# Kernel tuning notes

Measured on AMD Instinct MI355X. Metric: run time of the kernel, lower is better.

Reference implementation:

```python
"""One inference step of a hybrid decoder layer stack (Hymba-style parallel head groups: S5 diagonal SSM + Griffin RG-LRU) inside a Conformer-style macaron pair of half-step SwiGLU FFNs.

Inputs:
  x_prompt        (BATCH, SEQ, D_MODEL)            new prompt sequences, positions 0..SEQ-1
  x_sample        (DEC_BATCH, DEC_SEQ, D_MODEL)    new tokens at positions PAST_LEN..PAST_LEN+DEC_SEQ-1
  state_s5_re     (DEPTH, DEC_BATCH, S5_GROUPS, S5_STATE)  real part of S5 complex state
  state_s5_im     (DEPTH, DEC_BATCH, S5_GROUPS, S5_STATE)  imaginary part of S5 complex state
  state_lru_h     (DEPTH, DEC_BATCH, D_LRU)                RG-LRU hidden state
  state_lru_conv  (DEPTH, DEC_BATCH, CONV_W-1, D_LRU)      last CONV_W-1 conv input rows
  weights (leading DEPTH axis).
Output tuple:
  (y_prompt (BATCH,SEQ,D_MODEL), y_sample (DEC_BATCH,DEC_SEQ,D_MODEL),
   p_s5_re, p_s5_im (DEPTH,BATCH,S5_GROUPS,S5_STATE), p_lru_h (DEPTH,BATCH,D_LRU), p_lru_conv (DEPTH,BATCH,CONV_W-1,D_LRU),
   s_s5_re, s_s5_im (DEPTH,DEC_BATCH,S5_GROUPS,S5_STATE), s_lru_h (DEPTH,DEC_BATCH,D_LRU), s_lru_conv (DEPTH,DEC_BATCH,CONV_W-1,D_LRU))
"""
import math
import jax, jax.numpy as jnp
from jax import lax

D_MODEL = 2048
BATCH = 4
SEQ = 2048
DEPTH = 1
DEC_BATCH = 128
DEC_SEQ = 1

D_S5 = D_MODEL // 2
S5_GROUP = 16
S5_GROUPS = D_S5 // S5_GROUP
S5_STATE = 64
D_LRU = D_MODEL // 2
LRU_HEADS = 16
LRU_HEAD_DIM = D_LRU // LRU_HEADS
CONV_W = 4
LRU_C = 8.0
D_IN = D_S5 + 2 * D_LRU
D_MIX = D_S5 + D_LRU
D_FF = 11 * D_MODEL // 4
EPS = 1e-6


def _rmsnorm(x, g):
    xf = x.astype(jnp.float32)
    y = xf * lax.rsqrt(jnp.mean(xf * xf, axis=-1, keepdims=True) + EPS)
    return (y * g.astype(jnp.float32)).astype(x.dtype)


def _swiglu(x, w1, w3, w2):
    return (jax.nn.silu(x @ w1) * (x @ w3)) @ w2


def _linear_scan(a, b):
    def comb(e1, e2):
        a1, b1 = e1
        a2, b2 = e2
        return a2 * a1, a2 * b1 + b2
    return lax.associative_scan(comb, (a, b), axis=0)


def _s5(u, h0, lam_re, lam_im, log_dt, b_re, b_im, c_re, c_im, d_skip, w_glu, b_glu):
    f32 = jnp.float32
    bsz, L, _ = u.shape
    uf = u.astype(f32)
    lam = lax.complex(lam_re.astype(f32), lam_im.astype(f32))
    dt = jnp.exp(log_dt.astype(f32))[:, None]
    lam_bar = jnp.exp(lam * dt)
    b_mat = lax.complex(b_re.astype(f32), b_im.astype(f32))
    b_bar = ((lam_bar - 1.0) / lam)[..., None] * b_mat
    ug = uf.reshape(bsz, L, S5_GROUPS, S5_GROUP).transpose(1, 0, 2, 3)
    bu = jnp.einsum('lbgc,gpc->lbgp', ug.astype(jnp.complex64), b_bar)
    a = jnp.broadcast_to(lam_bar, (L, 1) + lam_bar.shape)
    a_cum, h = _linear_scan(a, bu)
    h = h + a_cum * h0[None]
    c_mat = lax.complex(c_re.astype(f32), c_im.astype(f32))
    y = jnp.real(jnp.einsum('lbgp,gcp->lbgc', h, c_mat))
    y = y.transpose(1, 0, 2, 3).reshape(bsz, L, D_S5) + d_skip.astype(f32) * uf
    g = jax.nn.gelu(y).astype(u.dtype)
    out = g * jax.nn.sigmoid(g @ w_glu + b_glu)
    return out, h[-1]


def _rglru(x, gate, conv_buf, h0, conv_w, conv_b, w_a, b_a, w_x, b_x, lam_l):
    f32 = jnp.float32
    bsz, L, _ = x.shape
    xp = jnp.concatenate([conv_buf.astype(x.dtype), x], axis=1)
    xc = conv_b + sum(xp[:, k:k + L] * conv_w[k] for k in range(CONV_W))
    new_buf = xp[:, L:]
    xh = xc.reshape(bsz, L, LRU_HEADS, LRU_HEAD_DIM)
    r = jax.nn.sigmoid(jnp.einsum('blhi,hij->blhj', xh, w_a).reshape(bsz, L, D_LRU) + b_a)
    i = jax.nn.sigmoid(jnp.einsum('blhi,hij->blhj', xh, w_x).reshape(bsz, L, D_LRU) + b_x)
    log_a = -LRU_C * r.astype(f32) * jax.nn.softplus(-lam_l.astype(f32))
    a = jnp.exp(log_a)
    bx = jnp.sqrt(-jnp.expm1(2.0 * log_a)) * (i.astype(f32) * xc.astype(f32))
    a_cum, h = _linear_scan(a.transpose(1, 0, 2), bx.transpose(1, 0, 2))
    h = h + a_cum * h0.astype(f32)[None]
    y = h.transpose(1, 0, 2).astype(x.dtype) * jax.nn.gelu(gate)
    return y, h[-1], new_buf


def _layer(x, s5_h0, lru_h0, conv_buf,
           g_ffn1, w1_a, w3_a, w2_a, g_mix, w_in,
           lam_re, lam_im, log_dt, b_re, b_im, c_re, c_im, d_skip, w_glu, b_glu,
           conv_w, conv_b, w_a, b_a, w_x, b_x, lam_l,
           g_out_s5, g_out_lru, w_out, g_ffn2, w1_b, w3_b, w2_b):
    x = x + 0.5 * _swiglu(_rmsnorm(x, g_ffn1), w1_a, w3_a, w2_a)
    xn = _rmsnorm(x, g_mix)
    proj = xn @ w_in
    u_s5 = proj[..., :D_S5]
    x_lru = proj[..., D_S5:D_S5 + D_LRU]
    gate = proj[..., D_S5 + D_LRU:]
    s5_out, s5_h = _s5(u_s5, s5_h0, lam_re, lam_im, log_dt, b_re, b_im, c_re, c_im, d_skip, w_glu, b_glu)
    lru_out, lru_h, new_buf = _rglru(x_lru, gate, conv_buf, lru_h0, conv_w, conv_b, w_a, b_a, w_x, b_x, lam_l)
    merged = jnp.concatenate([_rmsnorm(s5_out, g_out_s5), _rmsnorm(lru_out, g_out_lru)], axis=-1)
    x = x + merged @ w_out
    x = x + 0.5 * _swiglu(_rmsnorm(x, g_ffn2), w1_b, w3_b, w2_b)
    return x, s5_h, lru_h, new_buf


def setup_inputs(seed: int = 0) -> dict:
    key = jax.random.key(seed)
    ks = jax.random.split(key, 40)
    f32 = jnp.float32
    nrm = lambda k, shape, s: jax.random.normal(k, shape, f32) * s
    gain = lambda k, shape: 1.0 + 0.01 * jax.random.normal(k, shape, f32)
    n = jnp.arange(S5_STATE, dtype=f32)
    a0 = jax.random.uniform(ks[30], (DEPTH, D_LRU), f32, 0.9, 0.999)
    sig = a0 ** (1.0 / LRU_C)
    return {
        "x_prompt": nrm(ks[0], (BATCH, SEQ, D_MODEL), 1.0),
        "x_sample": nrm(ks[1], (DEC_BATCH, DEC_SEQ, D_MODEL), 1.0),
        "state_s5_re": nrm(ks[2], (DEPTH, DEC_BATCH, S5_GROUPS, S5_STATE), 0.1),
        "state_s5_im": nrm(ks[3], (DEPTH, DEC_BATCH, S5_GROUPS, S5_STATE), 0.1),
        "state_lru_h": nrm(ks[4], (DEPTH, DEC_BATCH, D_LRU), 0.5),
        "state_lru_conv": nrm(ks[5], (DEPTH, DEC_BATCH, CONV_W - 1, D_LRU), 1.0),
        "g_ffn1": gain(ks[6], (DEPTH, D_MODEL)),
        "w1_a": nrm(ks[7], (DEPTH, D_MODEL, D_FF), D_MODEL ** -0.5),
        "w3_a": nrm(ks[8], (DEPTH, D_MODEL, D_FF), D_MODEL ** -0.5),
        "w2_a": nrm(ks[9], (DEPTH, D_FF, D_MODEL), D_FF ** -0.5),
        "g_mix": gain(ks[10], (DEPTH, D_MODEL)),
        "w_in": nrm(ks[11], (DEPTH, D_MODEL, D_IN), D_MODEL ** -0.5),
        "lam_re": -0.5 + nrm(ks[12], (DEPTH, S5_GROUPS, S5_STATE), 0.01),
        "lam_im": math.pi * n + nrm(ks[13], (DEPTH, S5_GROUPS, S5_STATE), 0.01),
        "log_dt": jax.random.uniform(ks[14], (DEPTH, S5_GROUPS), f32, math.log(1e-3), math.log(1e-1)),
        "b_re": nrm(ks[15], (DEPTH, S5_GROUPS, S5_STATE, S5_GROUP), (2 * S5_GROUP) ** -0.5),
        "b_im": nrm(ks[16], (DEPTH, S5_GROUPS, S5_STATE, S5_GROUP), (2 * S5_GROUP) ** -0.5),
        "c_re": nrm(ks[17], (DEPTH, S5_GROUPS, S5_GROUP, S5_STATE), (2 * S5_STATE) ** -0.5),
        "c_im": nrm(ks[18], (DEPTH, S5_GROUPS, S5_GROUP, S5_STATE), (2 * S5_STATE) ** -0.5),
        "d_skip": nrm(ks[19], (DEPTH, D_S5), 1.0),
        "w_glu": nrm(ks[20], (DEPTH, D_S5, D_S5), D_S5 ** -0.5),
        "b_glu": nrm(ks[21], (DEPTH, D_S5), 0.01),
        "conv_w": nrm(ks[22], (DEPTH, CONV_W, D_LRU), CONV_W ** -0.5),
        "conv_b": nrm(ks[23], (DEPTH, D_LRU), 0.01),
        "w_a": nrm(ks[24], (DEPTH, LRU_HEADS, LRU_HEAD_DIM, LRU_HEAD_DIM), LRU_HEAD_DIM ** -0.5),
        "b_a": nrm(ks[25], (DEPTH, D_LRU), 0.01),
        "w_x": nrm(ks[26], (DEPTH, LRU_HEADS, LRU_HEAD_DIM, LRU_HEAD_DIM), LRU_HEAD_DIM ** -0.5),
        "b_x": nrm(ks[27], (DEPTH, D_LRU), 0.01),
        "lam_l": jnp.log(sig) - jnp.log1p(-sig),
        "g_out_s5": gain(ks[28], (DEPTH, D_S5)),
        "g_out_lru": gain(ks[29], (DEPTH, D_LRU)),
        "w_out": nrm(ks[31], (DEPTH, D_MIX, D_MODEL), D_MIX ** -0.5),
        "g_ffn2": gain(ks[32], (DEPTH, D_MODEL)),
        "w1_b": nrm(ks[33], (DEPTH, D_MODEL, D_FF), D_MODEL ** -0.5),
        "w3_b": nrm(ks[34], (DEPTH, D_MODEL, D_FF), D_MODEL ** -0.5),
        "w2_b": nrm(ks[35], (DEPTH, D_FF, D_MODEL), D_FF ** -0.5),
        "g_final": gain(ks[36], (D_MODEL,)),
    }


def reference(x_prompt, x_sample, state_s5_re, state_s5_im, state_lru_h, state_lru_conv,
              g_ffn1, w1_a, w3_a, w2_a, g_mix, w_in,
              lam_re, lam_im, log_dt, b_re, b_im, c_re, c_im, d_skip, w_glu, b_glu,
              conv_w, conv_b, w_a, b_a, w_x, b_x, lam_l,
              g_out_s5, g_out_lru, w_out, g_ffn2, w1_b, w3_b, w2_b, g_final):
    f32 = jnp.float32

    def run(x, s5_re0, s5_im0, lru0, conv0):
        s5_re_new, s5_im_new, lru_new, conv_new = [], [], [], []
        for l in range(DEPTH):
            h0 = lax.complex(s5_re0[l].astype(f32), s5_im0[l].astype(f32))
            x, s5_h, lru_h, buf = _layer(
                x, h0, lru0[l], conv0[l],
                g_ffn1[l], w1_a[l], w3_a[l], w2_a[l], g_mix[l], w_in[l],
                lam_re[l], lam_im[l], log_dt[l], b_re[l], b_im[l], c_re[l], c_im[l], d_skip[l], w_glu[l], b_glu[l],
                conv_w[l], conv_b[l], w_a[l], b_a[l], w_x[l], b_x[l], lam_l[l],
                g_out_s5[l], g_out_lru[l], w_out[l], g_ffn2[l], w1_b[l], w3_b[l], w2_b[l])
            s5_re_new.append(jnp.real(s5_h).astype(s5_re0.dtype))
            s5_im_new.append(jnp.imag(s5_h).astype(s5_im0.dtype))
            lru_new.append(lru_h.astype(lru0.dtype))
            conv_new.append(buf.astype(conv0.dtype))
        y = _rmsnorm(x, g_final)
        return y, jnp.stack(s5_re_new), jnp.stack(s5_im_new), jnp.stack(lru_new), jnp.stack(conv_new)

    bp = x_prompt.shape[0]
    dt_p = x_prompt.dtype
    zeros_s5 = jnp.zeros((DEPTH, bp, S5_GROUPS, S5_STATE), dt_p)
    zeros_lru = jnp.zeros((DEPTH, bp, D_LRU), dt_p)
    zeros_conv = jnp.zeros((DEPTH, bp, CONV_W - 1, D_LRU), dt_p)
    y_prompt, p_s5_re, p_s5_im, p_lru_h, p_lru_conv = run(x_prompt, zeros_s5, zeros_s5, zeros_lru, zeros_conv)
    y_sample, s_s5_re, s_s5_im, s_lru_h, s_lru_conv = run(x_sample, state_s5_re, state_s5_im, state_lru_h, state_lru_conv)
    return (y_prompt, y_sample, p_s5_re, p_s5_im, p_lru_h, p_lru_conv, s_s5_re, s_s5_im, s_lru_h, s_lru_conv)
```

## Files before the change

### kernel.hip

```cpp
#include <hip/hip_runtime.h>
#include <cstdio>
#include <cstdint>

#define LAS __attribute__((address_space(3)))
#define GAS __attribute__((address_space(1)))
typedef unsigned short bf16_t;
typedef short bf16x8 __attribute__((ext_vector_type(8)));
typedef float f32x4 __attribute__((ext_vector_type(4)));
typedef float f32x16 __attribute__((ext_vector_type(16)));
typedef unsigned u32x4 __attribute__((ext_vector_type(4)));
typedef unsigned u32x2 __attribute__((ext_vector_type(2)));

#ifndef MK_N_LAUNCHES
#define MK_N_LAUNCHES 1
#endif

constexpr int D = 2048, FF = 5632, DIN = 3072, DH = 1024;
constexpr int MP = 8192, MS = 128, M = MP + MS, MPAD = 8448;
constexpr int SEQ = 2048, NB = 4, NG = 64, NP = 64, GS = 16;
constexpr float EPS = 1e-6f;
constexpr int NPHASE = 10;
constexpr int NWAVES = 8;

constexpr size_t MiB = 1u << 20;
constexpr size_t WS_CTL = 0, CTL_ZERO_BYTES = 1 * MiB;
constexpr size_t WS_W13A = 1 * MiB, WS_W2A = 45 * MiB, WS_WIN = 67 * MiB, WS_WGLU = 79 * MiB, WS_WOUT = 81 * MiB, WS_W13B = 89 * MiB, WS_W2B = 133 * MiB;
constexpr size_t WS_S5M = 155 * MiB, WS_S5AUX = 171 * MiB;
constexpr size_t WS_XB = 172 * MiB;
constexpr size_t WS_X1 = 205 * MiB;
constexpr size_t WS_H = 271 * MiB;
constexpr size_t WS_U = 271 * MiB, WS_XLRU = WS_U + (size_t)MPAD * DH * 2, WS_GG = WS_XLRU + (size_t)MPAD * DH * 4, WS_MRG = WS_GG + (size_t)MPAD * DH * 2;
constexpr size_t WS_END = 370 * MiB;
static_assert(WS_MRG + (size_t)MPAD * D * 2 <= WS_END && WS_H + (size_t)MPAD * FF * 2 <= WS_END, "ws map");
constexpr int S5M_GROUP_BYTES = 256 * 1024;
constexpr int S5AUX_GROUP_FLOATS = 2304;
constexpr int CW_BAR = 4096;
constexpr size_t CTL_SSQ_BYTE = 262144;

constexpr int RING_BYTES = 131072;
constexpr int LDSCTL_OFF = RING_BYTES, MISC_OFF = LDSCTL_OFF + 320;
constexpr int LDS_BYTES = 147456;

__device__ __forceinline__ unsigned cvt_pk_bf16(float lo, float hi) { unsigned r; asm volatile("v_cvt_pk_bf16_f32 %0, %1, %2" : "=v"(r) : "v"(lo), "v"(hi)); return r; }
__device__ __forceinline__ float bf_lo(unsigned w) { return __uint_as_float(w << 16); }
__device__ __forceinline__ float bf_hi(unsigned w) { return __uint_as_float(w & 0xffff0000u); }
__device__ __forceinline__ float fexp(float x) { return __builtin_amdgcn_exp2f(x * 1.44269504089f); }
__device__ __forceinline__ float fsigmoid(float x) { return __builtin_amdgcn_rcpf(1.0f + fexp(-x)); }
__device__ __forceinline__ float fsilu(float x) { return x * fsigmoid(x); }
__device__ __forceinline__ float fgelu(float x) { return x * fsigmoid(1.5957691216057308f * (x + 0.044715f * x * x * x)); }
__device__ __forceinline__ u32x4 pack8(const f32x4 a, const f32x4 b) { u32x4 w; w.x = cvt_pk_bf16(a[0], a[1]); w.y = cvt_pk_bf16(a[2], a[3]); w.z = cvt_pk_bf16(b[0], b[1]); w.w = cvt_pk_bf16(b[2], b[3]); return w; }
__device__ __forceinline__ float dot4(const f32x4 a) { return (a[0] * a[0] + a[1] * a[1]) + (a[2] * a[2] + a[3] * a[3]); }
__device__ __forceinline__ float wave_sum(float v) {
#pragma unroll
    for (int o = 1; o < 64; o <<= 1) v += __shfl_xor(v, o);
    return v;
}
#define LDS_WAIT() asm volatile("s_waitcnt lgkmcnt(0)" ::: "memory")
#define VM_WAIT() asm volatile("s_waitcnt vmcnt(0)" ::: "memory")

namespace pg8 {
constexpr int BM = 256, BK = 64, HALF = 128, HTB = HALF * BK * 2, STAGE_BYTES = 8 * HTB, NXCD = 8, WGM = 8;
__host__ __device__ __forceinline__ int lds_byte(int r, int c) { const int st = (r >> 4) * 2 + (c >> 5), rr = r & 15, cc = c & 31, ob = rr * 64 + cc * 2; return st * 1024 + (ob ^ (((ob >> 9) & 1) << 5)); }
__host__ __device__ __forceinline__ void stage_rc(int b, int& R, int& C) { const int st = b / 1024, sb = b % 1024, swz = sb ^ (((sb >> 9) & 1) << 5); R = (st >> 1) * 16 + swz / 64; C = (st & 1) * 32 + (swz % 64) / 2; }
__host__ __device__ __forceinline__ int perm32(int rho) { const int n = rho >> 4, i = rho & 15; return 8 * (i >> 2) + 4 * n + (i & 3); }

struct Unit { int pm, pn, kt0, nkt; };
struct Gemm { const bf16_t* A; const bf16_t* Bt; int lda, ldb; };

struct StaticOrder {
    int nM, nN, nwg, G, c, nkt;
    __device__ void init(int nM_, int nN_, int nkt_, int G_, int c_) { nM = nM_; nN = nN_; nwg = nM * nN; G = G_; c = c_; nkt = nkt_; }
    __device__ bool next(int i, Unit& u) const {
        const long L = (long)i * G + c; if (L >= nwg) return false;
        int wgid = (int)L; { const int q = nwg / NXCD, r = nwg % NXCD, xcd = wgid % NXCD, off = wgid / NXCD; wgid = (xcd < r ? xcd * (q + 1) : r * (q + 1) + (xcd - r) * q) + off; }
        const int nig = WGM * nN, gid = wgid / nig, fm = gid * WGM, gsz = (nM - fm) < WGM ? (nM - fm) : WGM;
        u.pm = fm + ((wgid % nig) % gsz); u.pn = (wgid % nig) / gsz; u.kt0 = 0; u.nkt = nkt; return true;
    }
};

template <class Epi, class Sched>
__device__ __forceinline__ void gemm_phase(LAS unsigned char* lds, const Gemm g, const Sched& S, const Epi& E) {
    const int tid = threadIdx.x, wid = __builtin_amdgcn_readfirstlane(tid >> 6), lane = tid & 63, wr = wid >> 2, wc = wid & 3, fr = lane & 15, fq = lane >> 4;
    unsigned voffA[2], voffB[2];
#pragma unroll
    for (int i = 0; i < 2; ++i) { int R, C; stage_rc(tid * 16 + i * 8192, R, C); const int Rb = Epi::PERM ? ((R & ~31) + perm32(R & 31)) : R;
        voffA[i] = (unsigned)(R * g.lda + C) * 2u; voffB[i] = (unsigned)(Rb * g.ldb + C) * 2u; }
    const size_t kstep = (size_t)(BK * 2);
    const size_t hstepA = (size_t)HALF * g.lda * 2, hstepB = (size_t)HALF * g.ldb * 2;
    const size_t tstepA = 2 * hstepA, tstepB = 2 * hstepB;
    const unsigned ldsw = (unsigned)wid * 1024u;
    const int aoff = lds_byte(wr * 64 + fr, fq * 8), boff = lds_byte(wc * 32 + fr, fq * 8);
#define PG8_SA(b, h) (((b) * 2 + (h)) * HTB)
#define PG8_SB(b, h) ((4 + (b) * 2 + (h)) * HTB)
#define PG8_STAGE(bufoff, gbase, voff) do { _Pragma("unroll") for (int _i = 0; _i < 2; ++_i) \
        __builtin_amdgcn_global_load_lds((const unsigned*)((const char*)(gbase) + (voff)[_i]), (LAS unsigned*)(lds + (bufoff) + ldsw + _i * 8192), 16, 0, 0); } while (0)
#define PG8_LDA(dst, b, h) do { _Pragma("unroll") for (int m = 0; m < 4; ++m) _Pragma("unroll") for (int k = 0; k < 2; ++k) dst[m][k] = *(const LAS bf16x8*)(lds + PG8_SA(b, h) + aoff + m * 2048 + k * 1024); } while (0)
#define PG8_LDB(dst, b, h) do { _Pragma("unroll") for (int n = 0; n < 2; ++n) _Pragma("unroll") for (int k = 0; k < 2; ++k) dst[n][k] = *(const LAS bf16x8*)(lds + PG8_SB(b, h) + boff + n * 2048 + k * 1024); } while (0)
#define PG8_MMA(ai, bj, At, Bt) do { __builtin_amdgcn_s_setprio(1); _Pragma("unroll") for (int m = 0; m < 4; ++m) _Pragma("unroll") for (int n = 0; n < 2; ++n) _Pragma("unroll") for (int k = 0; k < 2; ++k) \
        acc[ai][bj][m][n] = __builtin_amdgcn_mfma_f32_16x16x32_bf16(Bt[n][k], At[m][k], acc[ai][bj][m][n], 0, 0, 0); __builtin_amdgcn_s_setprio(0); } while (0)
#define PG8_WAIT_V(n) asm volatile("s_waitcnt vmcnt(" #n ")" ::: "memory")
#define PG8_WAIT_L(n) asm volatile("s_waitcnt lgkmcnt(" #n ")" ::: "memory")
#define PG8_BAR __builtin_amdgcn_s_barrier()
#define PG8_SCHED __builtin_amdgcn_sched_barrier(0)
    Unit cur, nxt; int ui = 0;
    if (!S.next(0, cur)) return;
    f32x4 acc[2][2][4][2];
#pragma unroll
    for (int a = 0; a < 2; ++a)
#pragma unroll
// ... 28 lines not shown
            PG8_LDB(B0, 1, 0); PG8_LDB(B1, 1, 1); PG8_SCHED; PG8_LDA(At, 1, 0); PG8_STAGE(PG8_SA(0, 1), a2 + hstepA, voffA);
            PG8_WAIT_V(8); PG8_WAIT_L(0); PG8_BAR; PG8_MMA(0, 0, At, B0); PG8_MMA(0, 1, At, B1); PG8_BAR; PG8_SCHED;
            PG8_LDA(At, 1, 1); PG8_STAGE(PG8_SB(1, 0), b3, voffB); PG8_STAGE(PG8_SB(1, 1), b3 + hstepB, voffB); PG8_STAGE(PG8_SA(1, 0), a3, voffA);
            PG8_WAIT_V(8); PG8_WAIT_L(0); PG8_BAR; PG8_MMA(1, 0, At, B0); PG8_MMA(1, 1, At, B1); PG8_BAR; PG8_SCHED;
        }
        if (wr == 0) PG8_BAR;
        E(acc, cur, wr, wc, fr, fq);
        if (!has_next) break;
#pragma unroll
        for (int a = 0; a < 2; ++a)
#pragma unroll
            for (int b = 0; b < 2; ++b)
#pragma unroll
                for (int m = 0; m < 4; ++m)
#pragma unroll
                    for (int n = 0; n < 2; ++n) acc[a][b][m][n] = (f32x4){0.f, 0.f, 0.f, 0.f};
        cur = nxt; cA = nA; cB = nB; ++ui;
        if (wr == 1) PG8_BAR;
    }
    PG8_WAIT_V(0);
    PG8_BAR;
#undef PG8_SA
#undef PG8_SB
#undef PG8_STAGE
#undef PG8_LDA
#undef PG8_LDB
#undef PG8_MMA
#undef PG8_WAIT_V
#undef PG8_WAIT_L
#undef PG8_BAR
#undef PG8_SCHED
}

typedef f32x4 Acc[2][2][4][2];

struct EpiSwiGLU {
    static constexpr bool PERM = true, HAS_MID = false; static constexpr int MID_T = -1;
    bf16_t* O; const float* ssq;
    __device__ __forceinline__ void mid(Acc&, const Unit&, int, int, int, int) const {}
    __device__ __forceinline__ void operator()(const Acc& acc, const Unit& u, int wr, int wc, int fr, int fq) const {
        int row0 = u.pm * BM + wr * 64 + fr, colh = u.pn * 128 + wc * 32 + 8 * fq; asm volatile("" : "+v"(row0), "+v"(colh));
#pragma unroll
        for (int ai = 0; ai < 2; ++ai)
#pragma unroll
            for (int m = 0; m < 4; ++m) {
                const int row = row0 + ai * HALF + m * 16;
                const float r = rsqrtf(ssq[row] * (1.0f / D) + EPS);
                f32x4 h0, h1;
#pragma unroll
                for (int j = 0; j < 4; ++j) { h0[j] = fsilu(acc[ai][0][m][0][j] * r) * (acc[ai][1][m][0][j] * r); h1[j] = fsilu(acc[ai][0][m][1][j] * r) * (acc[ai][1][m][1][j] * r); }
                *(u32x4*)(O + (size_t)row * FF + colh) = pack8(h0, h1);
            }
    }
};
struct EpiResid {
    static constexpr bool PERM = true, HAS_MID = false; static constexpr int MID_T = -1;
    const float* xp; const float* xs; float* X1; bf16_t* XB; float* ssq;
    __device__ __forceinline__ void mid(Acc&, const Unit&, int, int, int, int) const {}
    __device__ __forceinline__ void operator()(const Acc& acc, const Unit& u, int wr, int wc, int fr, int fq) const {
        int row0 = u.pm * BM + wr * 64 + fr, col0 = u.pn * BM + wc * 32 + 8 * fq; asm volatile("" : "+v"(row0), "+v"(col0));
#pragma unroll
        for (int ai = 0; ai < 2; ++ai)
#pragma unroll
            for (int m = 0; m < 4; ++m) {
                const int row = row0 + ai * HALF + m * 16;
                const float* xr = row < MP ? xp + (size_t)row * D : (row < M ? xs + (size_t)(row - MP) * D : nullptr);
                float s = 0.f;
#pragma unroll
                for (int bj = 0; bj < 2; ++bj) {
                    const int c = col0 + bj * HALF;
                    f32x4 r0 = (f32x4){0.f, 0.f, 0.f, 0.f}, r1 = r0;
                    if (xr) { r0 = *(const f32x4*)(xr + c); r1 = *(const f32x4*)(xr + c + 4); }
                    const f32x4 v0 = r0 + 0.5f * acc[ai][bj][m][0], v1 = r1 + 0.5f * acc[ai][bj][m][1];
                    *(f32x4*)(X1 + (size_t)row * D + c) = v0; *(f32x4*)(X1 + (size_t)row * D + c + 4) = v1;
                    *(u32x4*)(XB + (size_t)row * D + c) = pack8(v0, v1);
                    s += dot4(v0) + dot4(v1);
                }
                s += __shfl_xor(s, 16); s += __shfl_xor(s, 32);
                if (fq == 0) atomicAdd(ssq + row, s);
            }
    }
};
struct EpiProj {
    static constexpr bool PERM = true, HAS_MID = false; static constexpr int MID_T = -1;
    bf16_t* U; float* XL; bf16_t* GG; const float* ssq;
    __device__ __forceinline__ void mid(Acc&, const Unit&, int, int, int, int) const {}
    __device__ __forceinline__ void operator()(const Acc& acc, const Unit& u, int wr, int wc, int fr, int fq) const {
        int row0 = u.pm * BM + wr * 64 + fr, col0 = (u.pn & 3) * BM + wc * 32 + 8 * fq; const int seg = u.pn >> 2; asm volatile("" : "+v"(row0), "+v"(col0));
#pragma unroll
        for (int ai = 0; ai < 2; ++ai)
#pragma unroll
            for (int m = 0; m < 4; ++m) {
                const int row = row0 + ai * HALF + m * 16;
                const float r = rsqrtf(ssq[row] * (1.0f / D) + EPS);
#pragma unroll
                for (int bj = 0; bj < 2; ++bj) {
                    const size_t o = (size_t)row * DH + col0 + bj * HALF;
                    f32x4 v0 = acc[ai][bj][m][0] * r, v1 = acc[ai][bj][m][1] * r;
                    if (seg == 0) { *(u32x4*)(U + o) = pack8(v0, v1); }
                    else if (seg == 1) { *(f32x4*)(XL + o) = v0; *(f32x4*)(XL + o + 4) = v1; }
                    else {
#pragma unroll
                        for (int j = 0; j < 4; ++j) { v0[j] = fgelu(v0[j]); v1[j] = fgelu(v1[j]); }
                        *(u32x4*)(GG + o) = pack8(v0, v1);
                    }
// ... 2 lines not shown
    }
};
struct EpiGlu {
    static constexpr bool PERM = true, HAS_MID = false; static constexpr int MID_T = -1;
    const bf16_t* GS; const float* bias; bf16_t* MRG; float* ssq;
    __device__ __forceinline__ void mid(Acc&, const Unit&, int, int, int, int) const {}
    __device__ __forceinline__ void operator()(const Acc& acc, const Unit& u, int wr, int wc, int fr, int fq) const {
        int row0 = u.pm * BM + wr * 64 + fr, col0 = u.pn * BM + wc * 32 + 8 * fq; asm volatile("" : "+v"(row0), "+v"(col0));
#pragma unroll
        for (int ai = 0; ai < 2; ++ai)
#pragma unroll
            for (int m = 0; m < 4; ++m) {
                const int row = row0 + ai * HALF + m * 16;
                float s = 0.f;
#pragma unroll
                for (int bj = 0; bj < 2; ++bj) {
                    const int c = col0 + bj * HALF;
                    const u32x4 gw = *(const u32x4*)(GS + (size_t)row * DH + c);
                    const f32x4 b0 = *(const f32x4*)(bias + c), b1 = *(const f32x4*)(bias + c + 4);
                    const f32x4 g0 = (f32x4){bf_lo(gw.x), bf_hi(gw.x), bf_lo(gw.y), bf_hi(gw.y)}, g1 = (f32x4){bf_lo(gw.z), bf_hi(gw.z), bf_lo(gw.w), bf_hi(gw.w)};
                    f32x4 v0, v1;
#pragma unroll
                    for (int j = 0; j < 4; ++j) { v0[j] = g0[j] * fsigmoid(acc[ai][bj][m][0][j] + b0[j]); v1[j] = g1[j] * fsigmoid(acc[ai][bj][m][1][j] + b1[j]); }
                    *(u32x4*)(MRG + (size_t)row * D + c) = pack8(v0, v1);
                    s += dot4(v0) + dot4(v1);
                }
                s += __shfl_xor(s, 16); s += __shfl_xor(s, 32);
                if (fq == 0) atomicAdd(ssq + row, s);
            }
    }
};
struct EpiOut {
    static constexpr bool PERM = true, HAS_MID = true; static constexpr int MID_T = 16;
    const float* ssq_s5; const float* ssq_lru; float* X1; bf16_t* XB; float* ssq;
    __device__ __forceinline__ void mid(Acc& acc, const Unit& u, int wr, int wc, int fr, int fq) const {
        int row0 = u.pm * BM + wr * 64 + fr; asm volatile("" : "+v"(row0));
#pragma unroll
        for (int ai = 0; ai < 2; ++ai)
#pragma unroll
            for (int m = 0; m < 4; ++m) {
                const int row = row0 + ai * HALF + m * 16;
                const float f = rsqrtf(ssq_s5[row] * (1.0f / DH) + EPS) * sqrtf(ssq_lru[row] * (1.0f / DH) + EPS);
#pragma unroll
                for (int bj = 0; bj < 2; ++bj)
#pragma unroll
                    for (int n = 0; n < 2; ++n) acc[ai][bj][m][n] = acc[ai][bj][m][n] * f;
            }
    }
    __device__ __forceinline__ void operator()(const Acc& acc, const Unit& u, int wr, int wc, int fr, int fq) const {
        int row0 = u.pm * BM + wr * 64 + fr, col0 = u.pn * BM + wc * 32 + 8 * fq; asm volatile("" : "+v"(row0), "+v"(col0));
#pragma unroll
        for (int ai = 0; ai < 2; ++ai)
#pragma unroll
            for (int m = 0; m < 4; ++m) {
                const int row = row0 + ai * HALF + m * 16;
                const float r = rsqrtf(ssq_lru[row] * (1.0f / DH) + EPS);
                float s = 0.f;
#pragma unroll
                for (int bj = 0; bj < 2; ++bj) {
                    float* p = X1 + (size_t)row * D + col0 + bj * HALF;
                    const f32x4 v0 = *(const f32x4*)p + r * acc[ai][bj][m][0], v1 = *(const f32x4*)(p + 4) + r * acc[ai][bj][m][1];
                    *(f32x4*)p = v0; *(f32x4*)(p + 4) = v1;
                    *(u32x4*)(XB + (size_t)row * D + col0 + bj * HALF) = pack8(v0, v1);
                    s += dot4(v0) + dot4(v1);
                }
                s += __shfl_xor(s, 16); s += __shfl_xor(s, 32);
                if (fq == 0) atomicAdd(ssq + row, s);
            }
    }
};
struct EpiFinal {
    static constexpr bool PERM = true, HAS_MID = false; static constexpr int MID_T = -1;
    const float* X1; float* out; float* ssq;
    __device__ __forceinline__ void mid(Acc&, const Unit&, int, int, int, int) const {}
    __device__ __forceinline__ void operator()(const Acc& acc, const Unit& u, int wr, int wc, int fr, int fq) const {
        int row0 = u.pm * BM + wr * 64 + fr, col0 = u.pn * BM + wc * 32 + 8 * fq; asm volatile("" : "+v"(row0), "+v"(col0));
#pragma unroll
        for (int ai = 0; ai < 2; ++ai)
#pragma unroll
            for (int m = 0; m < 4; ++m) {
                const int row = row0 + ai * HALF + m * 16;
                float s = 0.f;
                if (row < M) {
#pragma unroll
                    for (int bj = 0; bj < 2; ++bj) {
                        const size_t o = (size_t)row * D + col0 + bj * HALF;
                        const f32x4 v0 = *(const f32x4*)(X1 + o) + 0.5f * acc[ai][bj][m][0], v1 = *(const f32x4*)(X1 + o + 4) + 0.5f * acc[ai][bj][m][1];
                        *(f32x4*)(out + o) = v0; *(f32x4*)(out + o + 4) = v1;
                        s += dot4(v0) + dot4(v1);
                    }
                }
                s += __shfl_xor(s, 16); s += __shfl_xor(s, 32);
                if (fq == 0 && row < M) atomicAdd(ssq + row, s);
            }
    }
};
}

#define XB_TMO      128
#define XB_XCNT(j)  (256  + 64 * (j))
#define XB_XSUB(j)  (1280 + 64 * (j))
#define XB_XGEN(j)  (2304 + 64 * (j))
#define XB_TOP      3328
#define XB_TOPGEN   3392
#define XCD_BAR_WORDS 3456
#define XB_SPIN_CAP (1u << 18)
__device__ __forceinline__ unsigned xb_ld(unsigned* p)              { return __hip_atomic_load(p, __ATOMIC_RELAXED, __HIP_MEMORY_SCOPE_AGENT); }
__device__ __forceinline__ unsigned xb_add(unsigned* p, unsigned v) { return __hip_atomic_fetch_add(p, v, __ATOMIC_RELAXED, __HIP_MEMORY_SCOPE_AGENT); }
__device__ __forceinline__ unsigned xb_xcc_id() { return (unsigned)__builtin_amdgcn_s_getreg((3 << 11) | 20) & 0xFu; }
#define XB_SPIN(cond, bar) do { unsigned _sp = 0; while (cond) { __builtin_amdgcn_s_sleep(1); \
    if ((++_sp & 255u) == 0u) { if (xb_ld(&(bar)[XB_TMO])) break; if (_sp > XB_SPIN_CAP) { atomicAdd(&(bar)[XB_TMO], 1u); break; } } } } while (0)
struct XcdBarrier { unsigned* bar; unsigned x; volatile LAS unsigned* st; };
__device__ __forceinline__ XcdBarrier xcd_barrier_post(unsigned* bar, volatile LAS unsigned* st) {
    XcdBarrier b; b.bar = bar; b.x = xb_xcc_id(); b.st = st;
    if (threadIdx.x == 0) (void)xb_add(&bar[XB_XCNT(b.x)], 1u);
    return b;
}
__device__ __forceinline__ void xcd_barrier_complete(unsigned* bar, unsigned x, unsigned& nloc, unsigned& nx) {
    const unsigned G = gridDim.x * gridDim.y * gridDim.z;
    unsigned sum, cnt, mine, sp = 0u;
    for (;;) {
        sum = 0u; cnt = 0u; mine = 0u;
#pragma unroll
        for (unsigned j = 0; j < 16; ++j) { const unsigned c = xb_ld(&bar[XB_XCNT(j)]); sum += c; cnt += (c > 0u) ? 1u : 0u; mine = (j == x) ? c : mine; }
        if (sum == G) break;
        __builtin_amdgcn_s_sleep(1);
// ... 406 lines not shown
                if (half == 0) atomicAdd(ssq_lru + row, s);
            }
        }
    }
    if (!sample) {
        if (wave == 0 && lane < 16) a.out[O_PLRUH + (size_t)b * DH + ch0 + lane] = hcar;
        if (wave == 1 && lane < 48) { const int k = lane >> 4, n = lane & 15;
            a.out[O_PLRUC + ((size_t)b * 3 + k) * DH + ch0 + n] = XL[(size_t)(b * SEQ + SEQ - 3 + k) * DH + ch0 + n]; }
    }
    __syncthreads();
}

__global__ void __launch_bounds__(NWAVES * 64, 2) hymba_fwd(Args args) {
    extern __shared__ __attribute__((aligned(16))) unsigned char lds_raw[];
    LAS unsigned char* lds = (LAS unsigned char*)lds_raw;
    volatile LAS unsigned* MISC = (volatile LAS unsigned*)(lds + MISC_OFF);
    const int tid = threadIdx.x, lane = tid & 63, wave = __builtin_amdgcn_readfirstlane(tid >> 6);
    const int G = gridDim.x, bx = blockIdx.x;
    const int vcu = (G % 8 == 0) ? (bx % 8) * (G / 8) + bx / 8 : bx;
    unsigned char* ws = args.ws;
    unsigned* ctl = (unsigned*)(ws + WS_CTL);
    for (int u = tid; u < (LDS_BYTES - LDSCTL_OFF) / 4; u += NWAVES * 64) ((LAS unsigned*)(lds + LDSCTL_OFF))[u] = 0u;
    __syncthreads();
    XcdBarrier bar; bar.bar = ctl + CW_BAR; bar.x = 0; bar.st = nullptr;
    if (MK_N_LAUNCHES == 1) bar = xcd_barrier_post(ctl + CW_BAR, MISC + 8);
#define GRID_BAR() do { if (MK_N_LAUNCHES == 1) xcd_barrier(bar); } while (0)
    const int lo = args.ph_lo, hi = args.ph_hi;
#define IN(k) (lo <= (k) && (k) < hi)
#define BOTH(k) (IN(k) && IN((k) + 1))
    float* ssq = (float*)(ws + WS_CTL + CTL_SSQ_BYTE);
    float *ssq0 = ssq, *ssq1 = ssq + MPAD, *ssq_s5 = ssq + 2 * MPAD, *ssq_lru = ssq + 3 * MPAD, *ssq2 = ssq + 4 * MPAD, *ssq3 = ssq + 5 * MPAD;
    bf16_t* XB = (bf16_t*)(ws + WS_XB); float* X1 = (float*)(ws + WS_X1); bf16_t* HID = (bf16_t*)(ws + WS_H);
    bf16_t* U = (bf16_t*)(ws + WS_U); float* XL = (float*)(ws + WS_XLRU); bf16_t* GG = (bf16_t*)(ws + WS_GG); bf16_t* MRG = (bf16_t*)(ws + WS_MRG);
    constexpr int NM = MPAD / 256;

    if (IN(0)) { p0_prologue(args, lds, vcu, G, tid, lane, wave); if (BOTH(0)) GRID_BAR(); }
    if (IN(1)) {
        pg8::Gemm g{XB, (const bf16_t*)(ws + WS_W13A), D, D}; pg8::StaticOrder S; S.init(NM, 2 * FF / 256, D / 64, G, bx);
        pg8::EpiSwiGLU E{HID, ssq0};
        pg8::gemm_phase(lds, g, S, E);
        if (BOTH(1)) GRID_BAR();
    }
    if (IN(2)) {
        pg8::Gemm g{HID, (const bf16_t*)(ws + WS_W2A), FF, FF}; pg8::StaticOrder S; S.init(NM, D / 256, FF / 64, G, bx);
        pg8::EpiResid E{args.in[I_XP], args.in[I_XS], X1, XB, ssq1};
        pg8::gemm_phase(lds, g, S, E);
        if (BOTH(2)) GRID_BAR();
    }
    if (IN(3)) {
        pg8::Gemm g{XB, (const bf16_t*)(ws + WS_WIN), D, D}; pg8::StaticOrder S; S.init(NM, DIN / 256, D / 64, G, bx);
        pg8::EpiProj E{U, XL, GG, ssq1};
        pg8::gemm_phase(lds, g, S, E);
        if (BOTH(3)) GRID_BAR();
    }
    if (IN(4)) {
        { bf16_t* GS5 = XB; const int gw = bx * NWAVES + wave, NGW = G * NWAVES;
          for (int m = M + gw; m < MPAD; m += NGW) {
              ((u32x4*)(GS5 + (size_t)m * DH))[lane] = (u32x4){0u, 0u, 0u, 0u}; ((u32x4*)(GS5 + (size_t)m * DH))[64 + lane] = (u32x4){0u, 0u, 0u, 0u};
              ((u32x4*)(MRG + (size_t)m * D + DH))[lane] = (u32x4){0u, 0u, 0u, 0u}; ((u32x4*)(MRG + (size_t)m * D + DH))[64 + lane] = (u32x4){0u, 0u, 0u, 0u}; } }
        for (int it = bx; it < NB * NG; it += G) { const int b = it >> 6, g = ((it & 7) << 3) | ((it >> 3) & 7); s5_prompt(args, lds, b, g, tid, lane, wave); }
        for (int it = bx * NWAVES + wave; it < MS * NG; it += G * NWAVES) s5_sample(args, it >> 6, it & 63, lane);
        __syncthreads();
        for (int it = bx; it < NB * 64; it += G) lru_item(args, lds, false, it >> 6, (it >> 2) & 15, it & 3, tid, lane, wave);
        for (int it = bx; it < 64; it += G) lru_item(args, lds, true, 0, it >> 2, it & 3, tid, lane, wave);
        if (BOTH(4)) GRID_BAR();
    }
    if (IN(5)) {
        pg8::Gemm g{XB, (const bf16_t*)(ws + WS_WGLU), DH, DH}; pg8::StaticOrder S; S.init(NM, DH / 256, DH / 64, G, bx);
        pg8::EpiGlu E{XB, args.in[I_BGLU], MRG, ssq_s5};
        pg8::gemm_phase(lds, g, S, E);
        if (BOTH(5)) GRID_BAR();
    }
    if (IN(6)) {
        pg8::Gemm g{MRG, (const bf16_t*)(ws + WS_WOUT), D, D}; pg8::StaticOrder S; S.init(NM, D / 256, D / 64, G, bx);
        pg8::EpiOut E{ssq_s5, ssq_lru, X1, XB, ssq2};
        pg8::gemm_phase(lds, g, S, E);
        if (BOTH(6)) GRID_BAR();
    }
    if (IN(7)) {
        pg8::Gemm g{XB, (const bf16_t*)(ws + WS_W13B), D, D}; pg8::StaticOrder S; S.init(NM, 2 * FF / 256, D / 64, G, bx);
        pg8::EpiSwiGLU E{HID, ssq2};
        pg8::gemm_phase(lds, g, S, E);
        if (BOTH(7)) GRID_BAR();
    }
    if (IN(8)) {
        pg8::Gemm g{HID, (const bf16_t*)(ws + WS_W2B), FF, FF}; pg8::StaticOrder S; S.init(NM, D / 256, FF / 64, G, bx);
        pg8::EpiFinal E{X1, args.out, ssq3};
        pg8::gemm_phase(lds, g, S, E);
        if (BOTH(8)) GRID_BAR();
    }
    if (IN(9)) {
        const int gw = bx * NWAVES + wave, NGW = G * NWAVES;
        const f32x4* gf = (const f32x4*)args.in[I_GFINAL] + lane;
        for (int m = gw; m < M; m += NGW) {
            const float r = rsqrtf(ssq3[m] * (1.0f / D) + EPS);
            f32x4* o = (f32x4*)(args.out + (size_t)m * D) + lane;
#pragma unroll
            for (int j = 0; j < 8; ++j) o[64 * j] = o[64 * j] * gf[64 * j] * r;
        }
    }
#undef IN
#undef BOTH
#undef GRID_BAR
}

extern "C" void kernel_launch(void* const* d_in, const int* in_sizes, int n_in, void* d_out, int out_size, void* d_ws, size_t ws_size, hipStream_t stream) {
    static int grid = 0;
    if (grid == 0) {
        if (n_in != N_IN || in_sizes[0] != MP * D || (size_t)out_size != O_END || ws_size < WS_END) {
            fprintf(stderr, "kernel_launch: unexpected problem: n_in %d in0 %d out %d ws %zu (need %zu)\n", n_in, n_in > 0 ? in_sizes[0] : -1, out_size, ws_size, (size_t)WS_END); grid = -1; return; }
        int dev = 0, cus = 0;
        if (hipGetDevice(&dev) != hipSuccess || hipDeviceGetAttribute(&cus, hipDeviceAttributeMultiprocessorCount, dev) != hipSuccess) { grid = -1; return; }
        if (hipFuncSetAttribute((const void*)hymba_fwd, hipFuncAttributeMaxDynamicSharedMemorySize, LDS_BYTES) != hipSuccess) { fprintf(stderr, "kernel_launch: hipFuncSetAttribute failed\n"); grid = -1; return; }
        int per_cu = 0;
        if (hipOccupancyMaxActiveBlocksPerMultiprocessor(&per_cu, (const void*)hymba_fwd, NWAVES * 64, LDS_BYTES) != hipSuccess || per_cu < 1)
            fprintf(stderr, "kernel_launch: note: occupancy query reports %d workgroups per CU\n", per_cu);
        (void)hipGetLastError();
        grid = cus;
    }
    if (grid < 0) return;
    if (hipMemsetAsync((char*)d_ws + WS_CTL, 0, CTL_ZERO_BYTES, stream) != hipSuccess) { fprintf(stderr, "kernel_launch: memset failed\n"); return; }
    Args a{};
    for (int i = 0; i < N_IN; ++i) a.in[i] = (const float*)d_in[i];
    a.out = (float*)d_out; a.ws = (unsigned char*)d_ws;
    if (MK_N_LAUNCHES == 1) {
        a.ph_lo = 0; a.ph_hi = NPHASE;
        hipLaunchKernelGGL(hymba_fwd, dim3(grid), dim3(NWAVES * 64), LDS_BYTES, stream, a);
// ... 5 lines not shown
```

Baseline: 2.039 ms.

## Split-K the 128-row decode tail of each GEMM into fp32 slabs and reduce separately

The GEMM tile order changes from padded 33 M-tiles to 32 full prompt panels. The 128 decode rows become extra split-K work units that write fp32 partial sums into workspace slabs. New reduction phases add the slabs, apply the residual/norm epilogues for the decode rows, and write X1/XB/ssq or the final output. The aim is to avoid a padded, mostly empty last M-tile that runs the full K loop as a tail wave. The cost is two extra grid barriers, extra slab traffic and more phases.

```diff
diff --git a/kernel.hip b/kernel.hip
--- a/kernel.hip
+++ b/kernel.hip
@@ -19,7 +19,8 @@
 constexpr int MP = 8192, MS = 128, M = MP + MS, MPAD = 8448;
 constexpr int SEQ = 2048, NB = 4, NG = 64, NP = 64, GS = 16;
 constexpr float EPS = 1e-6f;
-constexpr int NPHASE = 10;
+constexpr int NPHASE = 12;
+constexpr int NMP = MP / 256;
 constexpr int NWAVES = 8;
 
 constexpr size_t MiB = 1u << 20;
@@ -30,8 +31,9 @@
 constexpr size_t WS_X1 = 205 * MiB;
 constexpr size_t WS_H = 271 * MiB;
 constexpr size_t WS_U = 271 * MiB, WS_XLRU = WS_U + (size_t)MPAD * DH * 2, WS_GG = WS_XLRU + (size_t)MPAD * DH * 4, WS_MRG = WS_GG + (size_t)MPAD * DH * 2;
-constexpr size_t WS_END = 370 * MiB;
-static_assert(WS_MRG + (size_t)MPAD * D * 2 <= WS_END && WS_H + (size_t)MPAD * FF * 2 <= WS_END, "ws map");
+constexpr size_t WS_SLAB = 362 * MiB;
+constexpr size_t WS_END = 373 * MiB;
+static_assert(WS_MRG + (size_t)MPAD * D * 2 <= WS_END && WS_H + (size_t)MPAD * FF * 2 <= WS_SLAB && WS_SLAB + (size_t)11 * MS * D * 4 <= WS_END, "ws map");
 constexpr int S5M_GROUP_BYTES = 256 * 1024;
 constexpr int S5AUX_GROUP_FLOATS = 2304;
 constexpr int CW_BAR = 4096;
@@ -67,14 +69,18 @@
 struct Unit { int pm, pn, kt0, nkt; };
 struct Gemm { const bf16_t* A; const bf16_t* Bt; int lda, ldb; };
 
-struct StaticOrder {
-    int nM, nN, nwg, G, c, nkt;
-    __device__ void init(int nM_, int nN_, int nkt_, int G_, int c_) { nM = nM_; nN = nN_; nwg = nM * nN; G = G_; c = c_; nkt = nkt_; }
+struct PanelOrder {
+    int nN, nwgP, G, c, nktFull, sliceKt, nExtra;
+    __device__ void init(int nN_, int nktFull_, int sliceKt_, int G_, int c_) { nN = nN_; nwgP = 32 * nN_; G = G_; c = c_; nktFull = nktFull_; sliceKt = sliceKt_; nExtra = nN_ * (nktFull_ / sliceKt_); }
     __device__ bool next(int i, Unit& u) const {
-        const long L = (long)i * G + c; if (L >= nwg) return false;
-        int wgid = (int)L; { const int q = nwg / NXCD, r = nwg % NXCD, xcd = wgid % NXCD, off = wgid / NXCD; wgid = (xcd < r ? xcd * (q + 1) : r * (q + 1) + (xcd - r) * q) + off; }
-        const int nig = WGM * nN, gid = wgid / nig, fm = gid * WGM, gsz = (nM - fm) < WGM ? (nM - fm) : WGM;
-        u.pm = fm + ((wgid % nig) % gsz); u.pn = (wgid % nig) / gsz; u.kt0 = 0; u.nkt = nkt; return true;
+        const long L = (long)i * G + c;
+        if (L < nwgP) {
+            int wgid = (int)L; { const int q = nwgP / NXCD, r = nwgP % NXCD, xcd = wgid % NXCD, off = wgid / NXCD; wgid = (xcd < r ? xcd * (q + 1) : r * (q + 1) + (xcd - r) * q) + off; }
+            const int nig = WGM * nN, gid = wgid / nig, fm = gid * WGM, gsz = (32 - fm) < WGM ? (32 - fm) : WGM;
+            u.pm = fm + ((wgid % nig) % gsz); u.pn = (wgid % nig) / gsz; u.kt0 = 0; u.nkt = nktFull; return true;
+        }
+        const int e = (int)(L - nwgP); if (e >= nExtra) return false;
+        u.pm = 32; u.pn = e % nN; u.kt0 = (e / nN) * sliceKt; u.nkt = sliceKt; return true;
     }
 };
 
@@ -169,8 +175,16 @@
 #undef PG8_SCHED
 }
 
+
 typedef f32x4 Acc[2][2][4][2];
-
+__device__ __forceinline__ void slab_store(const Acc& acc, const Unit& u, float* slab, int wr, int wc, int fr, int fq) {
+    int rowl = wr * 64 + fr, col0 = u.pn * BM + wc * 32 + 8 * fq; asm volatile("" : "+v"(rowl), "+v"(col0));
+    float* base = slab + (size_t)(u.kt0 / u.nkt) * ((size_t)MS * D);
+#pragma unroll
+    for (int m = 0; m < 4; ++m)
+#pragma unroll
+        for (int bj = 0; bj < 2; ++bj) { float* p = base + (size_t)(rowl + m * 16) * D + col0 + bj * HALF; *(f32x4*)p = acc[0][bj][m][0]; *(f32x4*)(p + 4) = acc[0][bj][m][1]; }
+}
 struct EpiSwiGLU {
     static constexpr bool PERM = true, HAS_MID = false; static constexpr int MID_T = -1;
     bf16_t* O; const float* ssq;
@@ -192,22 +206,22 @@
 };
 struct EpiResid {
     static constexpr bool PERM = true, HAS_MID = false; static constexpr int MID_T = -1;
-    const float* xp; const float* xs; float* X1; bf16_t* XB; float* ssq;
+    const float* xp; float* slab; float* X1; bf16_t* XB; float* ssq;
     __device__ __forceinline__ void mid(Acc&, const Unit&, int, int, int, int) const {}
     __device__ __forceinline__ void operator()(const Acc& acc, const Unit& u, int wr, int wc, int fr, int fq) const {
+        if (u.pm == 32) { slab_store(acc, u, slab, wr, wc, fr, fq); return; }
         int row0 = u.pm * BM + wr * 64 + fr, col0 = u.pn * BM + wc * 32 + 8 * fq; asm volatile("" : "+v"(row0), "+v"(col0));
 #pragma unroll
         for (int ai = 0; ai < 2; ++ai)
 #pragma unroll
             for (int m = 0; m < 4; ++m) {
                 const int row = row0 + ai * HALF + m * 16;
-                const float* xr = row < MP ? xp + (size_t)row * D : (row < M ? xs + (size_t)(row - MP) * D : nullptr);
+                const float* xr = xp + (size_t)row * D;
                 float s = 0.f;
 #pragma unroll
                 for (int bj = 0; bj < 2; ++bj) {
                     const int c = col0 + bj * HALF;
-                    f32x4 r0 = (f32x4){0.f, 0.f, 0.f, 0.f}, r1 = r0;
-                    if (xr) { r0 = *(const f32x4*)(xr + c); r1 = *(const f32x4*)(xr + c + 4); }
+                    const f32x4 r0 = *(const f32x4*)(xr + c), r1 = *(const f32x4*)(xr + c + 4);
                     const f32x4 v0 = r0 + 0.5f * acc[ai][bj][m][0], v1 = r1 + 0.5f * acc[ai][bj][m][1];
                     *(f32x4*)(X1 + (size_t)row * D + c) = v0; *(f32x4*)(X1 + (size_t)row * D + c + 4) = v1;
                     *(u32x4*)(XB + (size_t)row * D + c) = pack8(v0, v1);
@@ -276,8 +290,9 @@
 };
 struct EpiOut {
     static constexpr bool PERM = true, HAS_MID = true; static constexpr int MID_T = 16;
-    const float* ssq_s5; const float* ssq_lru; float* X1; bf16_t* XB; float* ssq;
+    const float* ssq_s5; const float* ssq_lru; float* X1; bf16_t* XB; float* ssq; float* slab;
     __device__ __forceinline__ void mid(Acc& acc, const Unit& u, int wr, int wc, int fr, int fq) const {
+        if (u.pm == 32) return;
         int row0 = u.pm * BM + wr * 64 + fr; asm volatile("" : "+v"(row0));
 #pragma unroll
         for (int ai = 0; ai < 2; ++ai)
@@ -292,6 +307,7 @@
             }
     }
     __device__ __forceinline__ void operator()(const Acc& acc, const Unit& u, int wr, int wc, int fr, int fq) const {
+        if (u.pm == 32) { slab_store(acc, u, slab, wr, wc, fr, fq); return; }
         int row0 = u.pm * BM + wr * 64 + fr, col0 = u.pn * BM + wc * 32 + 8 * fq; asm volatile("" : "+v"(row0), "+v"(col0));
 #pragma unroll
         for (int ai = 0; ai < 2; ++ai)
@@ -315,9 +331,10 @@
 };
 struct EpiFinal {
     static constexpr bool PERM = true, HAS_MID = false; static constexpr int MID_T = -1;
-    const float* X1; float* out; float* ssq;
+    const float* X1; float* out; float* ssq; float* slab;
     __device__ __forceinline__ void mid(Acc&, const Unit&, int, int, int, int) const {}
     __device__ __forceinline__ void operator()(const Acc& acc, const Unit& u, int wr, int wc, int fr, int fq) const {
+        if (u.pm == 32) { slab_store(acc, u, slab, wr, wc, fr, fq); return; }
         int row0 = u.pm * BM + wr * 64 + fr, col0 = u.pn * BM + wc * 32 + 8 * fq; asm volatile("" : "+v"(row0), "+v"(col0));
 #pragma unroll
         for (int ai = 0; ai < 2; ++ai)
@@ -325,17 +342,15 @@
             for (int m = 0; m < 4; ++m) {
                 const int row = row0 + ai * HALF + m * 16;
                 float s = 0.f;
-                if (row < M) {
-#pragma unroll
-                    for (int bj = 0; bj < 2; ++bj) {
-                        const size_t o = (size_t)row * D + col0 + bj * HALF;
-                        const f32x4 v0 = *(const f32x4*)(X1 + o) + 0.5f * acc[ai][bj][m][0], v1 = *(const f32x4*)(X1 + o + 4) + 0.5f * acc[ai][bj][m][1];
-                        *(f32x4*)(out + o) = v0; *(f32x4*)(out + o + 4) = v1;
-                        s += dot4(v0) + dot4(v1);
-                    }
+#pragma unroll
+                for (int bj = 0; bj < 2; ++bj) {
+                    const size_t o = (size_t)row * D + col0 + bj * HALF;
+                    const f32x4 v0 = *(const f32x4*)(X1 + o) + 0.5f * acc[ai][bj][m][0], v1 = *(const f32x4*)(X1 + o + 4) + 0.5f * acc[ai][bj][m][1];
+                    *(f32x4*)(out + o) = v0; *(f32x4*)(out + o + 4) = v1;
+                    s += dot4(v0) + dot4(v1);
                 }
                 s += __shfl_xor(s, 16); s += __shfl_xor(s, 32);
-                if (fq == 0 && row < M) atomicAdd(ssq + row, s);
+                if (fq == 0) atomicAdd(ssq + row, s);
             }
     }
 };
@@ -808,28 +823,46 @@
     float *ssq0 = ssq, *ssq1 = ssq + MPAD, *ssq_s5 = ssq + 2 * MPAD, *ssq_lru = ssq + 3 * MPAD, *ssq2 = ssq + 4 * MPAD, *ssq3 = ssq + 5 * MPAD;
     bf16_t* XB = (bf16_t*)(ws + WS_XB); float* X1 = (float*)(ws + WS_X1); bf16_t* HID = (bf16_t*)(ws + WS_H);
     bf16_t* U = (bf16_t*)(ws + WS_U); float* XL = (float*)(ws + WS_XLRU); bf16_t* GG = (bf16_t*)(ws + WS_GG); bf16_t* MRG = (bf16_t*)(ws + WS_MRG);
-    constexpr int NM = MPAD / 256;
+    float* SLAB = (float*)(ws + WS_SLAB); float* SLAB5 = (float*)(ws + WS_U);
+    const int gws = wave * G + bx;
 
     if (IN(0)) { p0_prologue(args, lds, vcu, G, tid, lane, wave); if (BOTH(0)) GRID_BAR(); }
     if (IN(1)) {
-        pg8::Gemm g{XB, (const bf16_t*)(ws + WS_W13A), D, D}; pg8::StaticOrder S; S.init(NM, 2 * FF / 256, D / 64, G, bx);
+        pg8::Gemm g{XB, (const bf16_t*)(ws + WS_W13A), D, D}; pg8::PanelOrder S; S.init(2 * FF / 256, D / 64, D / 64, G, bx);
         pg8::EpiSwiGLU E{HID, ssq0};
         pg8::gemm_phase(lds, g, S, E);
         if (BOTH(1)) GRID_BAR();
     }
     if (IN(2)) {
-        pg8::Gemm g{HID, (const bf16_t*)(ws + WS_W2A), FF, FF}; pg8::StaticOrder S; S.init(NM, D / 256, FF / 64, G, bx);
-        pg8::EpiResid E{args.in[I_XP], args.in[I_XS], X1, XB, ssq1};
+        pg8::Gemm g{HID, (const bf16_t*)(ws + WS_W2A), FF, FF}; pg8::PanelOrder S; S.init(D / 256, FF / 64, 8, G, bx);
+        pg8::EpiResid E{args.in[I_XP], SLAB, X1, XB, ssq1};
         pg8::gemm_phase(lds, g, S, E);
         if (BOTH(2)) GRID_BAR();
     }
     if (IN(3)) {
-        pg8::Gemm g{XB, (const bf16_t*)(ws + WS_WIN), D, D}; pg8::StaticOrder S; S.init(NM, DIN / 256, D / 64, G, bx);
+        if (gws < MS) {
+            const int row = MP + gws;
+            const f32x4* xr = (const f32x4*)(args.in[I_XS] + (size_t)gws * D) + lane; f32x4 v[8]; float sq = 0.f;
+#pragma unroll
+            for (int j = 0; j < 8; ++j) { f32x4 t = (f32x4){0.f, 0.f, 0.f, 0.f};
+#pragma unroll
+                for (int sl = 0; sl < 11; ++sl) t += ((const f32x4*)(SLAB + ((size_t)sl * MS + gws) * D) + lane)[64 * j];
+                v[j] = xr[64 * j] + 0.5f * t; sq += dot4(v[j]); }
+            sq = wave_sum(sq);
+#pragma unroll
+            for (int j = 0; j < 8; ++j) { ((f32x4*)(X1 + (size_t)row * D) + lane)[64 * j] = v[j];
+                u32x2 w; w.x = cvt_pk_bf16(v[j][0], v[j][1]); w.y = cvt_pk_bf16(v[j][2], v[j][3]); ((u32x2*)(XB + (size_t)row * D) + lane)[64 * j] = w; }
+            if (lane == 0) ssq1[row] = sq;
+        }
+        if (BOTH(3)) GRID_BAR();
+    }
+    if (IN(4)) {
+        pg8::Gemm g{XB, (const bf16_t*)(ws + WS_WIN), D, D}; pg8::PanelOrder S; S.init(DIN / 256, D / 64, D / 64, G, bx);
         pg8::EpiProj E{U, XL, GG, ssq1};
         pg8::gemm_phase(lds, g, S, E);
-        if (BOTH(3)) GRID_BAR();
-    }
-    if (IN(4)) {
+        if (BOTH(4)) GRID_BAR();
+    }
+    if (IN(5)) {
         { bf16_t* GS5 = XB; const int gw = bx * NWAVES + wave, NGW = G * NWAVES;
           for (int m = M + gw; m < MPAD; m += NGW) {
               ((u32x4*)(GS5 + (size_t)m * DH))[lane] = (u32x4){0u, 0u, 0u, 0u}; ((u32x4*)(GS5 + (size_t)m * DH))[64 + lane] = (u32x4){0u, 0u, 0u, 0u};
@@ -839,36 +872,65 @@
         __syncthreads();
         for (int it = bx; it < NB * 64; it += G) lru_item(args, lds, false, it >> 6, (it >> 2) & 15, it & 3, tid, lane, wave);
         for (int it = bx; it < 64; it += G) lru_item(args, lds, true, 0, it >> 2, it & 3, tid, lane, wave);
-        if (BOTH(4)) GRID_BAR();
-    }
-    if (IN(5)) {
-        pg8::Gemm g{XB, (const bf16_t*)(ws + WS_WGLU), DH, DH}; pg8::StaticOrder S; S.init(NM, DH / 256, DH / 64, G, bx);
+        if (BOTH(5)) GRID_BAR();
+    }
+    if (IN(6)) {
+        pg8::Gemm g{XB, (const bf16_t*)(ws + WS_WGLU), DH, DH}; pg8::PanelOrder S; S.init(DH / 256, DH / 64, DH / 64, G, bx);
         pg8::EpiGlu E{XB, args.in[I_BGLU], MRG, ssq_s5};
         pg8::gemm_phase(lds, g, S, E);
-        if (BOTH(5)) GRID_BAR();
-    }
-    if (IN(6)) {
-        pg8::Gemm g{MRG, (const bf16_t*)(ws + WS_WOUT), D, D}; pg8::StaticOrder S; S.init(NM, D / 256, D / 64, G, bx);
-        pg8::EpiOut E{ssq_s5, ssq_lru, X1, XB, ssq2};
+        if (BOTH(6)) GRID_BAR();
+    }
+    if (IN(7)) {
+        pg8::Gemm g{MRG, (const bf16_t*)(ws + WS_WOUT), D, D}; pg8::PanelOrder S; S.init(D / 256, D / 64, 4, G, bx);
+        pg8::EpiOut E{ssq_s5, ssq_lru, X1, XB, ssq2, SLAB5};
         pg8::gemm_phase(lds, g, S, E);
-        if (BOTH(6)) GRID_BAR();
-    }
-    if (IN(7)) {
-        pg8::Gemm g{XB, (const bf16_t*)(ws + WS_W13B), D, D}; pg8::StaticOrder S; S.init(NM, 2 * FF / 256, D / 64, G, bx);
+        if (BOTH(7)) GRID_BAR();
+    }
+    if (IN(8)) {
+        if (gws < MS) {
+            const int row = MP + gws;
+            const float rs = rsqrtf(ssq_s5[row] * (1.0f / DH) + EPS), rl = rsqrtf(ssq_lru[row] * (1.0f / DH) + EPS);
+            f32x4 v[8]; float sq = 0.f;
+#pragma unroll
+            for (int j = 0; j < 8; ++j) { f32x4 t0 = (f32x4){0.f, 0.f, 0.f, 0.f}, t1 = t0;
+#pragma unroll
+                for (int sl = 0; sl < 4; ++sl) { t0 += ((const f32x4*)(SLAB5 + ((size_t)sl * MS + gws) * D) + lane)[64 * j]; t1 += ((const f32x4*)(SLAB5 + ((size_t)(sl + 4) * MS + gws) * D) + lane)[64 * j]; }
+                v[j] = ((const f32x4*)(X1 + (size_t)row * D) + lane)[64 * j] + rs * t0 + rl * t1; sq += dot4(v[j]); }
+            sq = wave_sum(sq);
+#pragma unroll
+            for (int j = 0; j < 8; ++j) { ((f32x4*)(X1 + (size_t)row * D) + lane)[64 * j] = v[j];
+                u32x2 w; w.x = cvt_pk_bf16(v[j][0], v[j][1]); w.y = cvt_pk_bf16(v[j][2], v[j][3]); ((u32x2*)(XB + (size_t)row * D) + lane)[64 * j] = w; }
+            if (lane == 0) ssq2[row] = sq;
+        }
+        if (BOTH(8)) GRID_BAR();
+    }
+    if (IN(9)) {
+        pg8::Gemm g{XB, (const bf16_t*)(ws + WS_W13B), D, D}; pg8::PanelOrder S; S.init(2 * FF / 256, D / 64, D / 64, G, bx);
         pg8::EpiSwiGLU E{HID, ssq2};
         pg8::gemm_phase(lds, g, S, E);
-        if (BOTH(7)) GRID_BAR();
-    }
-    if (IN(8)) {
-        pg8::Gemm g{HID, (const bf16_t*)(ws + WS_W2B), FF, FF}; pg8::StaticOrder S; S.init(NM, D / 256, FF / 64, G, bx);
-        pg8::EpiFinal E{X1, args.out, ssq3};
+        if (BOTH(9)) GRID_BAR();
+    }
+    if (IN(10)) {
+        pg8::Gemm g{HID, (const bf16_t*)(ws + WS_W2B), FF, FF}; pg8::PanelOrder S; S.init(D / 256, FF / 64, 8, G, bx);
+        pg8::EpiFinal E{X1, args.out, ssq3, SLAB};
         pg8::gemm_phase(lds, g, S, E);
-        if (BOTH(8)) GRID_BAR();
-    }
-    if (IN(9)) {
+        if (BOTH(10)) GRID_BAR();
+    }
+    if (IN(11)) {
+        const f32x4* gf = (const f32x4*)args.in[I_GFINAL] + lane;
+        if (gws < MS) {
+            const int row = MP + gws; f32x4 v[8]; float sq = 0.f;
+#pragma unroll
+            for (int j = 0; j < 8; ++j) { f32x4 t = (f32x4){0.f, 0.f, 0.f, 0.f};
+#pragma unroll
+                for (int sl = 0; sl < 11; ++sl) t += ((const f32x4*)(SLAB + ((size_t)sl * MS + gws) * D) + lane)[64 * j];
+                v[j] = ((const f32x4*)(X1 + (size_t)row * D) + lane)[64 * j] + 0.5f * t; sq += dot4(v[j]); }
+            const float r = rsqrtf(wave_sum(sq) * (1.0f / D) + EPS);
+#pragma unroll
+            for (int j = 0; j < 8; ++j) ((f32x4*)(args.out + (size_t)row * D) + lane)[64 * j] = v[j] * gf[64 * j] * r;
+        }
         const int gw = bx * NWAVES + wave, NGW = G * NWAVES;
-        const f32x4* gf = (const f32x4*)args.in[I_GFINAL] + lane;
-        for (int m = gw; m < M; m += NGW) {
+        for (int m = gw; m < MP; m += NGW) {
             const float r = rsqrtf(ssq3[m] * (1.0f / D) + EPS);
             f32x4* o = (f32x4*)(args.out + (size_t)m * D) + lane;
 #pragma unroll
```

Measured after the change: 1.833 ms. -10.1%, faster.
